# Performance work log

Hardware: AMD Instinct MI355X
Metric: run time of the kernel (lower is better)

The kernel has to match this reference:

```python
import jax, jax.numpy as jnp
from jax import lax
import numpy as np

D_MODEL = 1024
BATCH = 4
SEQ = 8192
DEPTH = 1

MEM_LEN = 256
HEAD_DIM = 64
NSA_HEADS = 8
NSA_KV_HEADS = 2
NSA_GROUP = NSA_HEADS // NSA_KV_HEADS
SB_HEADS = 8
MIX_WIDTH = (NSA_HEADS + SB_HEADS) * HEAD_DIM
CMP_LEN = 32
CMP_STRIDE = 16
CMP_HIDDEN = 256
SEL_BLOCK = 64
SEL_TOPK = 16
WINDOW = 512
Q_BLOCK = 128
ROT_DIM = HEAD_DIM // 4
ROPE_THETA = 500000.0
MEM_HEADS = 4
D_FF = 2816
NORM_EPS = 1e-6
NEG = -1e30
FORCE_SCORE = 1e4

KV_W = NSA_KV_HEADS * HEAD_DIM
IN_SPLITS = [NSA_HEADS * HEAD_DIM, KV_W, KV_W, KV_W, KV_W, KV_W, KV_W, NSA_HEADS * 3,
             SB_HEADS * HEAD_DIM, SB_HEADS * HEAD_DIM, SB_HEADS * HEAD_DIM]
IN_COLS = sum(IN_SPLITS)


def rms_norm(x, g):
    x32 = x.astype(jnp.float32)
    y = x32 * lax.rsqrt(jnp.mean(x32 * x32, axis=-1, keepdims=True) + NORM_EPS)
    return (y * g.astype(jnp.float32)).astype(x.dtype)


def rope_angles(pos):
    freqs = ROPE_THETA ** (-jnp.arange(0, ROT_DIM, 2, dtype=jnp.float32) / ROT_DIM)
    return pos.astype(jnp.float32)[..., None] * freqs


def apply_rope(x, ang):
    half = ROT_DIM // 2
    x1, x2, xp = x[..., :half], x[..., half:ROT_DIM], x[..., ROT_DIM:]
    c = jnp.cos(ang).astype(x.dtype)
    s = jnp.sin(ang).astype(x.dtype)
    return jnp.concatenate([x1 * c - x2 * s, x2 * c + x1 * s, xp], axis=-1)


def masked_softmax(s, mask):
    s = jnp.where(mask, s.astype(jnp.float32), NEG)
    m = jnp.max(s, axis=-1, keepdims=True)
    p = jnp.where(mask, jnp.exp(s - m), 0.0)
    return p / jnp.maximum(jnp.sum(p, axis=-1, keepdims=True), 1e-30)


def swiglu(h, wg, wu, wd):
    return (jax.nn.silu(h @ wg) * (h @ wu)) @ wd


def overlap_matrix(n_cmp, n_sel):
    cs = np.arange(n_cmp)[:, None] * CMP_STRIDE
    ss = np.arange(n_sel)[None, :] * SEL_BLOCK
    ov = np.minimum(cs + CMP_LEN, ss + SEL_BLOCK) - np.maximum(cs, ss)
    return jnp.asarray(np.clip(ov, 0, None).astype(np.float32) / CMP_LEN)


def compress(t, pe, w1, w2):
    B, H, T, dk = t.shape
    ratio = CMP_LEN // CMP_STRIDE
    n_chunks = T // CMP_STRIDE
    n_cmp = n_chunks - ratio + 1
    chunks = t.reshape(B, H, n_chunks, CMP_STRIDE, dk)
    blocks = jnp.concatenate([chunks[:, :, r:r + n_cmp] for r in range(ratio)], axis=3)
    blocks = blocks + pe
    flat = blocks.reshape(B, H, n_cmp, CMP_LEN * dk)
    return jax.nn.gelu(flat @ w1) @ w2


def nsa_mixer(q, k_cmp, v_cmp, k_sel, v_sel, k_win, v_win, gates, pos,
              pe_k, w1_k, w2_k, pe_v, w1_v, w2_v, g_q, g_kc, g_ks, g_kw):
    B, T = q.shape[:2]
    dk = HEAD_DIM
    scale = dk ** -0.5
    ang = rope_angles(pos)
    q = q.reshape(B, T, NSA_KV_HEADS, NSA_GROUP, dk).transpose(0, 2, 3, 1, 4)
    q = apply_rope(rms_norm(q, g_q), ang[:, None, None])

    def heads(t):
        return t.reshape(B, T, NSA_KV_HEADS, dk).transpose(0, 2, 1, 3)

    n_cmp = (T - CMP_LEN) // CMP_STRIDE + 1
    cmp_end = jnp.arange(n_cmp) * CMP_STRIDE + CMP_LEN - 1
    ang_c = rope_angles(pos[:, cmp_end])
    kc = apply_rope(rms_norm(compress(heads(k_cmp), pe_k, w1_k, w2_k), g_kc), ang_c[:, None])
    vc = compress(heads(v_cmp), pe_v, w1_v, w2_v)
    n_sel = T // SEL_BLOCK
    top_n = min(SEL_TOPK, n_sel)
    ks_blocks = apply_rope(rms_norm(heads(k_sel), g_ks), ang[:, None]).reshape(B, NSA_KV_HEADS, n_sel, SEL_BLOCK, dk)
    vs_blocks = heads(v_sel).reshape(B, NSA_KV_HEADS, n_sel, SEL_BLOCK, dk)
    w_ov = overlap_matrix(n_cmp, n_sel)
    pad = ((0, 0), (0, 0), (WINDOW, 0), (0, 0))
    kw_pad = jnp.pad(apply_rope(rms_norm(heads(k_win), g_kw), ang[:, None]), pad)
    vw_pad = jnp.pad(heads(v_win), pad)
    gates = jax.nn.sigmoid(gates.reshape(B, T, NSA_KV_HEADS, NSA_GROUP, 3).transpose(0, 2, 3, 1, 4))

    bi = jnp.arange(B)[:, None, None, None]
    hi = jnp.arange(NSA_KV_HEADS)[None, :, None, None]
    jblk = jnp.arange(n_sel)

    def block_fn(i):
        s0 = i * Q_BLOCK
        tq = s0 + jnp.arange(Q_BLOCK)
        qb = lax.dynamic_slice_in_dim(q, s0, Q_BLOCK, axis=3)
        gb = lax.dynamic_slice_in_dim(gates, s0, Q_BLOCK, axis=3)
        m_c = cmp_end[None, :] <= tq[:, None]
        p_c = masked_softmax(jnp.einsum('bhgqd,bhnd->bhgqn', qb, kc) * scale, m_c)
        o_c = jnp.einsum('bhgqn,bhnd->bhgqd', p_c, vc)
        imp = jnp.einsum('bhgqn,nj->bhqj', p_c, w_ov)
        cur = tq // SEL_BLOCK
        valid = jblk[None, :] * SEL_BLOCK <= tq[:, None]
        forced = (jblk[None, :] == 0) | (jblk[None, :] == cur[:, None]) | (jblk[None, :] == cur[:, None] - 1)
        score = jnp.where(valid & forced, FORCE_SCORE, jnp.where(valid, imp, -1.0))
        _, idx = lax.top_k(score, top_n)
        ksb = ks_blocks[bi, hi, idx].reshape(B, NSA_KV_HEADS, Q_BLOCK, top_n * SEL_BLOCK, dk)
        vsb = vs_blocks[bi, hi, idx].reshape(B, NSA_KV_HEADS, Q_BLOCK, top_n * SEL_BLOCK, dk)
        kpos = (idx[..., None] * SEL_BLOCK + jnp.arange(SEL_BLOCK)).reshape(B, NSA_KV_HEADS, Q_BLOCK, -1)
        m_s = (kpos <= tq[:, None])[:, :, None]
        p_s = masked_softmax(jnp.einsum('bhgqd,bhqkd->bhgqk', qb, ksb) * scale, m_s)
        o_s = jnp.einsum('bhgqk,bhqkd->bhgqd', p_s, vsb)
        kwb = lax.dynamic_slice_in_dim(kw_pad, s0, Q_BLOCK + WINDOW, axis=2)
        vwb = lax.dynamic_slice_in_dim(vw_pad, s0, Q_BLOCK + WINDOW, axis=2)
        kpos_w = s0 - WINDOW + jnp.arange(Q_BLOCK + WINDOW)
        diff = tq[:, None] - kpos_w[None, :]
        m_w = (kpos_w[None, :] >= 0) & (diff >= 0) & (diff < WINDOW)
        p_w = masked_softmax(jnp.einsum('bhgqd,bhkd->bhgqk', qb, kwb) * scale, m_w)
        o_w = jnp.einsum('bhgqk,bhkd->bhgqd', p_w, vwb)
        o = gb[..., 0:1] * o_c + gb[..., 1:2] * o_s + gb[..., 2:3] * o_w
        return o.astype(q.dtype)

    out = lax.map(block_fn, jnp.arange(T // Q_BLOCK))
    return out.transpose(1, 0, 4, 2, 3, 5).reshape(B, T, NSA_HEADS * dk)


def stick_breaking(q, k, v):
    B, T = q.shape[:2]
    dk = HEAD_DIM
    scale = dk ** -0.5

    def heads(t):
        return t.reshape(B, T, SB_HEADS, dk).transpose(0, 2, 1, 3)

    q, k, v = heads(q), heads(k), heads(v)
    kpos = jnp.arange(T)

    def block_fn(i):
        s0 = i * Q_BLOCK
        tq = s0 + jnp.arange(Q_BLOCK)
        qb = lax.dynamic_slice_in_dim(q, s0, Q_BLOCK, axis=2)
        z = jnp.einsum('bhqd,bhkd->bhqk', qb, k).astype(jnp.float32) * scale
        mask = kpos[None, :] < tq[:, None]
        log_rem = jnp.where(mask, jax.nn.log_sigmoid(-z), 0.0)
        suffix = lax.cumsum(log_rem, axis=3, reverse=True) - log_rem
        a = jnp.where(mask, jnp.exp(jax.nn.log_sigmoid(z) + suffix), 0.0)
        return jnp.einsum('bhqk,bhkd->bhqd', a, v).astype(q.dtype)

    out = lax.map(block_fn, jnp.arange(T // Q_BLOCK))
    return out.transpose(1, 0, 3, 2, 4).reshape(B, T, SB_HEADS * dk)


def memory_cross_attention(h, mem_n, wq, wk, wv, wo, g_q, g_k):
    B, T = h.shape[:2]
    M = mem_n.shape[1]
    q = rms_norm((h @ wq).reshape(B, T, MEM_HEADS, HEAD_DIM), g_q)
    k = rms_norm((mem_n @ wk).reshape(B, M, MEM_HEADS, HEAD_DIM), g_k)
    v = (mem_n @ wv).reshape(B, M, MEM_HEADS, HEAD_DIM)
    s = jnp.einsum('bqhd,bkhd->bhqk', q, k).astype(jnp.float32) * HEAD_DIM ** -0.5
    p = jax.nn.softmax(s, axis=-1)
    o = jnp.einsum('bhqk,bkhd->bqhd', p, v).astype(h.dtype).reshape(B, T, MEM_HEADS * HEAD_DIM)
    return o @ wo


def setup_inputs(seed: int = 0) -> dict:
    key = jax.random.key(seed)
    ks = iter(jax.random.split(key, 40))

    def dense(shape, fan_in):
        return jax.random.normal(next(ks), (DEPTH,) + shape, jnp.float32) * fan_in ** -0.5

    def gain(n):
        return 1.0 + 0.05 * jax.random.normal(next(ks), (DEPTH, n), jnp.float32)

    x = jax.random.normal(next(ks), (BATCH, SEQ, D_MODEL), jnp.float32)
    mem = jax.random.normal(next(ks), (BATCH, MEM_LEN, D_MODEL), jnp.float32)
    start = jax.random.randint(next(ks), (BATCH, 1), 0, 4096, dtype=jnp.int32)
    positions = (start + jnp.arange(SEQ, dtype=jnp.int32)[None, :]).astype(jnp.int32)
    return {
        "x": x, "mem": mem, "positions": positions,
        "ffn1_norm": gain(D_MODEL),
        "ffn1_wg": dense((D_MODEL, D_FF), D_MODEL),
        "ffn1_wu": dense((D_MODEL, D_FF), D_MODEL),
        "ffn1_wd": dense((D_FF, D_MODEL), D_FF),
        "mix_norm": gain(D_MODEL),
        "w_in": dense((D_MODEL, IN_COLS), D_MODEL),
        "nsa_q_norm": gain(HEAD_DIM),
        "nsa_kc_norm": gain(HEAD_DIM),
        "nsa_ks_norm": gain(HEAD_DIM),
        "nsa_kw_norm": gain(HEAD_DIM),
        "cmp_pos_k": 0.1 * jax.random.normal(next(ks), (DEPTH, CMP_LEN, HEAD_DIM), jnp.float32),
        "cmp_w1_k": dense((CMP_LEN * HEAD_DIM, CMP_HIDDEN), CMP_LEN * HEAD_DIM),
        "cmp_w2_k": dense((CMP_HIDDEN, HEAD_DIM), CMP_HIDDEN),
        "cmp_pos_v": 0.1 * jax.random.normal(next(ks), (DEPTH, CMP_LEN, HEAD_DIM), jnp.float32),
        "cmp_w1_v": dense((CMP_LEN * HEAD_DIM, CMP_HIDDEN), CMP_LEN * HEAD_DIM),
        "cmp_w2_v": dense((CMP_HIDDEN, HEAD_DIM), CMP_HIDDEN),
        "w_out": dense((MIX_WIDTH, D_MODEL), MIX_WIDTH),
        "mem_x_norm": gain(D_MODEL),
        "mem_kv_norm": gain(D_MODEL),
        "mem_wq": dense((D_MODEL, MEM_HEADS * HEAD_DIM), D_MODEL),
        "mem_wk": dense((D_MODEL, MEM_HEADS * HEAD_DIM), D_MODEL),
        "mem_wv": dense((D_MODEL, MEM_HEADS * HEAD_DIM), D_MODEL),
        "mem_q_norm": gain(HEAD_DIM),
        "mem_k_norm": gain(HEAD_DIM),
        "mem_wo": dense((MEM_HEADS * HEAD_DIM, D_MODEL), MEM_HEADS * HEAD_DIM),
        "ffn2_norm": gain(D_MODEL),
        "ffn2_wg": dense((D_MODEL, D_FF), D_MODEL),
        "ffn2_wu": dense((D_MODEL, D_FF), D_MODEL),
        "ffn2_wd": dense((D_FF, D_MODEL), D_FF),
    }


def reference(x, mem, positions, ffn1_norm, ffn1_wg, ffn1_wu, ffn1_wd, mix_norm, w_in,
              nsa_q_norm, nsa_kc_norm, nsa_ks_norm, nsa_kw_norm,
              cmp_pos_k, cmp_w1_k, cmp_w2_k, cmp_pos_v, cmp_w1_v, cmp_w2_v, w_out,
              mem_x_norm, mem_kv_norm, mem_wq, mem_wk, mem_wv, mem_q_norm, mem_k_norm, mem_wo,
# ... rest of the reference not shown
```

## Files before the change

### kernel.hip

```cpp
#include <hip/hip_runtime.h>
#include <hip/hip_cooperative_groups.h>
#include <cstdio>
#include <cstdint>
#include <cmath>
namespace cg = cooperative_groups;

constexpr int B_ = 4, T_ = 8192, D_ = 1024, NT = B_ * T_;
constexpr int MEM_ = 256, NMEM = B_ * MEM_;
constexpr int FF = 2816, INC = 2840, INP = 3072;
constexpr int NCMP = 511;
constexpr float EPS = 1e-6f;
constexpr float Q_SCALE = 0.125f * 1.4426950408889634f;
constexpr int NTHR = 512, NWV = 8;
constexpr int C_QN = 0, C_KC = 512, C_VC = 640, C_KS = 768, C_VS = 896, C_KW = 1024, C_VW = 1152, C_GT = 1280, C_QS = 1304, C_KSB = 1816, C_VSB = 2328;

constexpr size_t MiB = (size_t)1 << 20;
constexpr size_t WS_CTL = 0;
constexpr size_t WS_WGU1 = 1 * MiB, WS_WD1 = 12 * MiB, WS_WGU2 = 18 * MiB, WS_WD2 = 29 * MiB;
constexpr size_t WS_WIN = 35 * MiB, WS_WOUT = 41 * MiB, WS_WMQ = 43 * MiB, WS_WMKV = 43 * MiB + MiB / 2, WS_WMO = 44 * MiB + MiB / 2;
constexpr size_t WS_WC1K = 45 * MiB, WS_WC1V = 46 * MiB;
constexpr size_t WS_ROPEC = 47 * MiB, WS_ROPES = 48 * MiB;
constexpr size_t WS_GATES = 49 * MiB;
constexpr size_t WS_IDX = 52 * MiB;
constexpr size_t WS_SELM = 64 * MiB;
// ... 476 lines not shown
            __builtin_amdgcn_fence(__ATOMIC_ACQUIRE, "agent");
            xb_add(&bar[XB_XGEN(b.x)], 1u);
            asm volatile("s_waitcnt vmcnt(0)" ::: "memory");
        } else {
            if (old == gen * nloc) {
                __builtin_amdgcn_fence(__ATOMIC_RELEASE, "agent");
                asm volatile("s_waitcnt vmcnt(0)" ::: "memory"); }
            __builtin_amdgcn_fence(__ATOMIC_ACQUIRE, "agent");
            XB_SPIN(xb_ld(&bar[XB_XGEN(b.x)]) == gen, bar);
            asm volatile("s_waitcnt vmcnt(0)" ::: "memory");
        }
    }
    __syncthreads();
}


template <class RowMap>
__device__ __forceinline__ void transpose_item(const float* W, int K, int N, bf16* WT, LAS float* scr, int item2, int lane, const RowMap& rowmap, const float* gk = nullptr) {
    const int nblk = (N + 31) / 32; const int c4 = lane & 7, c = lane & 7;
    typedef float f4v __attribute__((ext_vector_type(4)));
    f4v v[2][8];
#pragma unroll
    for (int q = 0; q < 2; ++q) { const int item = 2 * item2 + q, kb = item / nblk, nb = item % nblk, k0 = 64 * kb, n0 = 32 * nb; const bool okn = n0 + 4 * c4 < N;
#pragma unroll
        for (int i = 0; i < 8; ++i) { const int kk = 8 * i + (lane >> 3);
            v[q][i] = (f4v){0.f, 0.f, 0.f, 0.f};
            if (okn) v[q][i] = __builtin_nontemporal_load((const f4v*)(W + (size_t)(k0 + kk) * N + n0 + 4 * c4)); } }
#pragma unroll
    for (int q = 0; q < 2; ++q) { const int item = 2 * item2 + q, kb = item / nblk, k0 = 64 * kb; LAS float* sc = scr + q * (64 * 33);
#pragma unroll
        for (int i = 0; i < 8; ++i) { const int kk = 8 * i + (lane >> 3); f4v t = v[q][i];
            if (gk) t = t * gk[k0 + kk];
            LAS float* d = sc + kk * 33 + 4 * c4; d[0] = t[0]; d[1] = t[1]; d[2] = t[2]; d[3] = t[3]; } }
    asm volatile("s_waitcnt lgkmcnt(0)" ::: "memory");
#pragma unroll
    for (int q = 0; q < 2; ++q) { const int item = 2 * item2 + q, kb = item / nblk, nb = item % nblk, k0 = 64 * kb, n0 = 32 * nb; const LAS float* sc = scr + q * (64 * 33);
#pragma unroll
        for (int j = 0; j < 4; ++j) { const int n = (lane >> 3) + 8 * j; const LAS float* sp = sc + (8 * c) * 33 + n;
            v4u o; o.x = pk2(sp[0 * 33], sp[1 * 33]); o.y = pk2(sp[2 * 33], sp[3 * 33]); o.z = pk2(sp[4 * 33], sp[5 * 33]); o.w = pk2(sp[6 * 33], sp[7 * 33]);
            if (n0 + n < N) *(v4u*)(WT + (size_t)rowmap(n0 + n) * K + k0 + 8 * c) = o; } }
    asm volatile("s_waitcnt lgkmcnt(0)" ::: "memory");
}
struct RmGate { __device__ int operator()(int n) const { return (n >> 7) * 256 + (n & 127); } };
struct RmUp { __device__ int operator()(int n) const { return (n >> 7) * 256 + 128 + (n & 127); } };
struct RmOff { int off; __device__ int operator()(int n) const { return n + off; } };
struct RmMemHead { __device__ int operator()(int n) const { return colmap_head(n >> 6, n & 63); } };
struct RmWin { __device__ int operator()(int n) const {
    if (n < C_KC) { const int h = n >> 6, d = n & 63; return (h >> 2) * 256 + colmap_rope(h & 3, d); }
    if (n < C_VC) return 3 * 256 + (n - C_KC);
    if (n < C_KS) return 3 * 256 + 128 + (n - C_VC);
    if (n < C_VS) { const int k = n - C_KS; return 2 * 256 + colmap_rope(k >> 6, k & 63); }
    if (n < C_KW) return 4 * 256 + (n - C_VS);
    if (n < C_VW) { const int k = n - C_KW; return 2 * 256 + colmap_rope(2 + (k >> 6), k & 63); }
    if (n < C_GT) return 4 * 256 + 128 + (n - C_VW);
    if (n < C_QS) return 5 * 256 + (n - C_GT);
    if (n < C_KSB) return 6 * 256 + (n - C_QS);
    if (n < C_VSB) return 8 * 256 + (n - C_KSB);
    return 10 * 256 + (n - C_VSB);
} };
__device__ __forceinline__ void ph_rmsnorm_bf16(const float* X, const float* g, bf16* O, int rows, float* rms_out = nullptr) {
    const int lane = tid_() & 63, wv = tid_() >> 6; const int S = gridDim.x * NWV;
    typedef float f4v __attribute__((ext_vector_type(4)));
    for (int r0 = blockIdx.x * NWV + wv; r0 < rows; r0 += 4 * S) {
        f4v v[4][4];
#pragma unroll
        for (int q = 0; q < 4; ++q) { const int r = r0 + q * S;
            if (r < rows) {
#pragma unroll
                for (int j = 0; j < 4; ++j) v[q][j] = __builtin_nontemporal_load((const f4v*)(X + (size_t)r * D_) + lane + 64 * j); } }
#pragma unroll
        for (int q = 0; q < 4; ++q) { const int r = r0 + q * S;
            if (r < rows) {
                float ss = 0.f;
#pragma unroll
                for (int j = 0; j < 4; ++j) ss += v[q][j][0] * v[q][j][0] + v[q][j][1] * v[q][j][1] + v[q][j][2] * v[q][j][2] + v[q][j][3] * v[q][j][3];
                const float ms = wave_sum(ss) * (1.f / D_) + EPS, rs = rsqrtf(ms);
                if (rms_out && lane == 0) rms_out[r] = sqrtf(ms);
                unsigned long long* o8 = (unsigned long long*)(O + (size_t)r * D_);
#pragma unroll
                for (int j = 0; j < 4; ++j) { const float4 gg = ((const float4*)g)[lane + 64 * j];
                    o8[lane + 64 * j] = (unsigned long long)pk2(v[q][j][0] * rs * gg.x, v[q][j][1] * rs * gg.y) | ((unsigned long long)pk2(v[q][j][2] * rs * gg.z, v[q][j][3] * rs * gg.w) << 32); } } }
    }
}
__device__ __forceinline__ void ph_prologue(const Params& p, LAS unsigned char* lds) {
    const int lane = tid_() & 63, wv = tid_() >> 6;
    LAS float* scr = (LAS float*)(lds + wv * 17408);
    constexpr int I_G = (D_ / 64) * (FF / 32) / 2, I_D = (FF / 64) * (D_ / 32) / 2, I_IN = (D_ / 64) * ((INC + 31) / 32) / 2, I_OUT = (D_ / 64) * (D_ / 32) / 2, I_M = (D_ / 64) * (256 / 32) / 2, I_MO = (256 / 64) * (D_ / 32) / 2, I_C1 = (2048 / 64) * (256 / 32) / 2;
    static_assert(((D_ / 64) * ((INC + 31) / 32)) % 2 == 0 && ((FF / 32) % 2) == 0, "items go in pairs");
    constexpr int NITEMS = 4 * I_G + 2 * I_D + I_IN + I_OUT + 3 * I_M + I_MO + 2 * I_C1;
    unsigned char* ws = p.ws;
    for (int it = blockIdx.x * NWV + wv; it < NITEMS; it += gridDim.x * NWV) {
        int r = it;
        if (r < I_G) { transpose_item(p.in[4], D_, FF, (bf16*)(ws + WS_WGU1), scr, r, lane, RmGate()); continue; } r -= I_G;
        if (r < I_G) { transpose_item(p.in[5], D_, FF, (bf16*)(ws + WS_WGU1), scr, r, lane, RmUp()); continue; } r -= I_G;
        if (r < I_D) { transpose_item(p.in[6], FF, D_, (bf16*)(ws + WS_WD1), scr, r, lane, RmOff{0}); continue; } r -= I_D;
        if (r < I_G) { transpose_item(p.in[29], D_, FF, (bf16*)(ws + WS_WGU2), scr, r, lane, RmGate(), p.in[28]); continue; } r -= I_G;
        if (r < I_G) { transpose_item(p.in[30], D_, FF, (bf16*)(ws + WS_WGU2), scr, r, lane, RmUp(), p.in[28]); continue; } r -= I_G;
        if (r < I_D) { transpose_item(p.in[31], FF, D_, (bf16*)(ws + WS_WD2), scr, r, lane, RmOff{0}); continue; } r -= I_D;
        if (r < I_IN) { transpose_item(p.in[8], D_, INC, (bf16*)(ws + WS_WIN), scr, r, lane, RmWin(), p.in[7]); continue; } r -= I_IN;
        if (r < I_OUT) { transpose_item(p.in[19], D_, D_, (bf16*)(ws + WS_WOUT), scr, r, lane, RmOff{0}); continue; } r -= I_OUT;
        if (r < I_M) { transpose_item(p.in[22], D_, 256, (bf16*)(ws + WS_WMQ), scr, r, lane, RmMemHead(), p.in[20]); continue; } r -= I_M;
        if (r < I_M) { transpose_item(p.in[23], D_, 256, (bf16*)(ws + WS_WMKV), scr, r, lane, RmMemHead()); continue; } r -= I_M;
        if (r < I_M) { transpose_item(p.in[24], D_, 256, (bf16*)(ws + WS_WMKV), scr, r, lane, RmOff{256}); continue; } r -= I_M;
        if (r < I_MO) { transpose_item(p.in[27], 256, D_, (bf16*)(ws + WS_WMO), scr, r, lane, RmOff{0}); continue; } r -= I_MO;
        if (r < I_C1) { transpose_item(p.in[14], 2048, 256, (bf16*)(ws + WS_WC1K), scr, r, lane, RmOff{0}); continue; } r -= I_C1;
        transpose_item(p.in[17], 2048, 256, (bf16*)(ws + WS_WC1V), scr, r, lane, RmOff{0});
    }
    float* rc = (float*)(ws + WS_ROPEC); float* rs = (float*)(ws + WS_ROPES);
    for (int i = blockIdx.x * NTHR + tid_(); i < NT * 8; i += gridDim.x * NTHR) {
        const float ang = (float)p.pos[i >> 3] * ROPE_FREQ[i & 7];
        float s, c; sincos_acc(ang, s, c); rc[i] = c; rs[i] = s;
    }
    for (int i = blockIdx.x * NTHR + tid_(); i < 3 * NT; i += gridDim.x * NTHR) ((float*)(ws + WS_ROWSQ))[i] = 0.f;
    if (blockIdx.x < 64) {
        const int i = tid_(), kv = i >> 8, j = i & 255; const float* pe = kv ? p.in[16] : p.in[13]; const float* w1 = kv ? p.in[17] : p.in[14];
        float a = 0.f;
#pragma unroll 8
        for (int k = 32 * blockIdx.x; k < 32 * blockIdx.x + 32; ++k) a = fmaf(pe[k], w1[(size_t)k * 256 + j], a);
        ((float*)(ws + WS_BIASP))[blockIdx.x * 512 + i] = a;
    }
    for (int i = blockIdx.x * NTHR + tid_(); i < 2 * 64 * 256; i += gridDim.x * NTHR) { const int kv = i >> 14, n = (i >> 8) & 63, k = i & 255; ((bf16*)(ws + WS_W2T))[i] = (bf16)f2bf((kv ? p.in[18] : p.in[15])[k * 64 + n]); }
    if (blockIdx.x == 1 && tid_() < 64) {
        const int l_ = tid_(); float* gm = (float*)(ws + WS_GMAX);
        const float m0 = wave_max(fabsf(p.in[9][l_])), m1 = wave_max(fabsf(p.in[10][l_])), m2 = wave_max(fabsf(p.in[11][l_])), m3 = wave_max(fabsf(p.in[12][l_])), m4 = wave_max(fabsf(p.in[25][l_])), m5 = wave_max(fabsf(p.in[26][l_]));
        if (l_ == 0) { gm[0] = m0; gm[1] = m1; gm[2] = m2; gm[3] = m3; gm[4] = m4; gm[5] = m5; } }
    if (blockIdx.x == 0 && tid_() < 64) { float* gt = (float*)(ws + WS_GTAB); gt[tid_()] = p.in[9][tid_()]; gt[64 + tid_()] = p.in[11][tid_()]; gt[128 + tid_()] = p.in[12][tid_()]; }
    ph_rmsnorm_bf16(p.in[1], p.in[21], (bf16*)(ws + WS_XN) + (size_t)NT * D_, NMEM);
    ph_rmsnorm_bf16(p.in[0], p.in[3], (bf16*)(ws + WS_XN), NT, (float*)(ws + WS_RMS1));
}

__device__ __forceinline__ void ph_bias_finish(const Params& p) {
    if (blockIdx.x == 0) { const int i = tid_(); const float* part = (const float*)(p.ws + WS_BIASP); float a = 0.f;
#pragma unroll 8
        for (int b = 0; b < 64; ++b) a += part[b * 512 + i];
        ((float*)(p.ws + WS_BIASC))[i] = a; }
}

__device__ __forceinline__ void ph_cmp2(const Params& p) {
    const bf16* HC = (const bf16*)(p.ws + WS_HC);
    const float* rc = (const float*)(p.ws + WS_ROPEC); const float* rs = (const float*)(p.ws + WS_ROPES);
    const int lane = tid_() & 63, wv = tid_() >> 6;
    for (int it = blockIdx.x * NWV + wv; it < 2 * 8 * NCMP; it += gridDim.x * NWV) {
        const int kv = it / (8 * NCMP), rem = it % (8 * NCMP), bh = rem / NCMP, n = rem % NCMP, b = bh >> 1;
        const float* w2 = kv ? p.in[18] : p.in[15];
        const bf16* h = HC + ((size_t)(kv * 8 + bh) * 512 + n) * 256;
        float acc = 0.f;
        for (int jj = 0; jj < 256; ++jj) acc = fmaf(bf2f(h[jj]), w2[jj * 64 + lane], acc);
        if (kv) { ((bf16*)(p.ws + WS_VCB))[((size_t)bh * 512 + n) * 64 + lane] = (bf16)f2bf(acc); continue; }
        const float r = rsqrtf(wave_sum(acc * acc) * (1.f / 64.f) + EPS);
        float y = acc * r * p.in[10][lane];
        const float yp = shx<8>(y);
        const int m = b * T_ + 16 * n + 31;
        if (lane < 16) { const float c = rc[m * 8 + (lane & 7)], s = rs[m * 8 + (lane & 7)]; y = (lane < 8) ? (y * c - yp * s) : (y * c + yp * s); }
        ((bf16*)(p.ws + WS_KCB))[((size_t)bh * 512 + n) * 64 + lane] = (bf16)f2bf(y);
    }
}

namespace fa {
typedef short bf16x8 __attribute__((ext_vector_type(8)));
typedef short s16x4 __attribute__((ext_vector_type(4)));
typedef float f32x16 __attribute__((ext_vector_type(16)));
typedef short v4i16_t __attribute__((ext_vector_type(4)));
typedef LAS const char* lptr;
typedef float f32x4v __attribute__((ext_vector_type(4)));
__device__ __forceinline__ int crow(int r, int hi) { return (r & 3) + 8 * (r >> 2) + 4 * hi; }
__device__ __forceinline__ unsigned cvtpk(float lo, float hi) { unsigned r; asm volatile("v_cvt_pk_bf16_f32 %0, %1, %2" : "=v"(r) : "v"(lo), "v"(hi)); return r; }
__device__ __forceinline__ unsigned wave_or(unsigned v) {
    int x = (int)v; x |= shxi<1>(x); x |= shxi<2>(x); x |= shxi<4>(x); x |= shxi<8>(x); x |= shxi<16>(x); x |= shxi<32>(x);
    return (unsigned)__builtin_amdgcn_readfirstlane(x);
}
struct KVRegs { v4u k, v; };
__device__ __forceinline__ void kv_load(KVRegs& r, const bf16* Kg, const bf16* Vg, int ldk, int ldv, int tid) {
    r.k = *(const v4u*)(Kg + (size_t)(tid >> 3) * ldk + (tid & 7) * 8);
    r.v = *(const v4u*)(Vg + (size_t)(tid >> 3) * ldv + (tid & 7) * 8);
}
__device__ __forceinline__ void kv_store(const KVRegs& r, LAS char* Kb, LAS char* Vb, int tid) {
    const int key = tid >> 3, c = tid & 7;
    *(LAS v4u*)(Kb + c * 1024 + ((key ^ c) * 16)) = r.k;
    *(LAS v4u*)(Vb + (c >> 2) * 4096 + key * 64 + (((c & 3) * 16) ^ (((key >> 2) & 1) << 5))) = r.v;
}
__device__ __forceinline__ void qk_tile(f32x16& p0, f32x16& p1, lptr Kb, const bf16x8 (&qf)[4], int r32, int hi) {
    lptr kb = Kb + hi * 1024;
    f32x16 a = {}, b = {};
#pragma unroll
    for (int d0 = 0; d0 < 4; ++d0) {
        const int ko = (r32 ^ (2 * d0 + hi)) * 16;
        const bf16x8 b0 = *(LAS const bf16x8*)(kb + d0 * 2048 + ko), b1 = *(LAS const bf16x8*)(kb + d0 * 2048 + 512 + ko);
        a = __builtin_amdgcn_mfma_f32_32x32x16_bf16(b0, qf[d0], a, 0, 0, 0);
        b = __builtin_amdgcn_mfma_f32_32x32x16_bf16(b1, qf[d0], b, 0, 0, 0);
    }
// ... 217 lines not shown
                for (int t8 = 0; t8 < 8; ++t8) {
                    if (((cmask >> (8 * t8)) & 1ull) == 0ull) continue;
                    const LAS float* row = IMP + (8 * w + t8) * IMPS;
                    const int j0 = lane, j1 = lane + 64;
                    const bool c0 = j0 >= 1 && j0 <= cur - 2, c1 = j1 <= cur - 2;
                    const unsigned u0 = c0 ? __float_as_uint(row[j0 - 1]) : 0u, u1 = c1 ? __float_as_uint(row[j1 - 1]) : 0u;
                    unsigned thr = 0u;
#pragma unroll 1
                    for (int bit = 30; bit >= 0; --bit) {
                        const unsigned cd = thr | (1u << bit);
                        const int cnt = __popcll(__ballot(u0 >= cd)) + __popcll(__ballot(u1 >= cd));
                        if (cnt >= need) thr = cd;
                    }
                    const bool g0 = c0 && u0 > thr, g1 = c1 && u1 > thr, e0 = c0 && u0 == thr, e1 = c1 && u1 == thr;
                    const int rem = need - (__popcll(__ballot(g0)) + __popcll(__ballot(g1)));
                    const unsigned long long b0 = __ballot(e0), b1 = __ballot(e1);
                    bool s0 = g0 || (e0 && __popcll(b0 & ltmask) < rem);
                    bool s1 = g1 || (e1 && __popcll(b0) + __popcll(b1 & ltmask) < rem);
                    s0 = s0 || (j0 <= cur && (j0 == 0 || j0 == cur || j0 == cur - 1));
                    s1 = s1 || (j1 <= cur && (j1 == cur || j1 == cur - 1));
                    const unsigned long long mlo = __ballot(s0), mhi = __ballot(s1);
                    if (lane == 0) { v4u mk; mk.x = (unsigned)mlo; mk.y = (unsigned)(mlo >> 32); mk.z = (unsigned)mhi; mk.w = (unsigned)(mhi >> 32);
                        asm volatile("s_waitcnt vmcnt(0)" ::: "memory");
                        *(v4u*)(SELM + ((size_t)bh * T_ + t0 + 8 * w + t8) * 4) = mk; }
                }
            }
        }
    }
}

#define TOF_SB(n) (ktop - (n))
namespace fa {
template <bool MASK>
__device__ __forceinline__ void sb_tile(f32x16& p0, f32x16& p1, float& Rl, int tq, int kb, int hi) {
    f32x16 l0, l1;
#pragma unroll
    for (int r = 0; r < 16; ++r) {
        float c0 = __builtin_amdgcn_rcpf(1.0f + __builtin_amdgcn_exp2f(p0[r])), c1 = __builtin_amdgcn_rcpf(1.0f + __builtin_amdgcn_exp2f(p1[r]));
        if (MASK) { const int k0 = kb + (r & 3) + 8 * (r >> 2); c0 = k0 < tq ? c0 : 1.0f; c1 = k0 + 32 < tq ? c1 : 1.0f; }
        l0[r] = c0; l1[r] = c1;
    }
    float tot[8], pto[8];
#pragma unroll
    for (int k = 0; k < 8; ++k) { const f32x16& X = (k >> 2) ? l1 : l0; const int r0 = 4 * (k & 3); tot[k] = (X[r0] * X[r0 + 1]) * (X[r0 + 2] * X[r0 + 3]); pto[k] = shx<32>(tot[k]); }
    float above = Rl;
#pragma unroll
    for (int k = 7; k >= 0; --k) {
        f32x16& X = (k >> 2) ? l1 : l0; f32x16& Z = (k >> 2) ? p1 : p0; const int r0 = 4 * (k & 3);
        const float ab = hi == 0 ? above * pto[k] : above;
        const float x3 = X[r0 + 3], x2 = X[r0 + 2], x1 = X[r0 + 1], x0 = X[r0];
        const float f3 = ab, f2 = f3 * x3, f1 = f2 * x2, f0 = f1 * x1;
        Z[r0 + 3] = f3 - f3 * x3; Z[r0 + 2] = f2 - f2 * x2; Z[r0 + 1] = f1 - f1 * x1; Z[r0] = f0 - f0 * x0;
        above *= tot[k] * pto[k];
    }
    Rl = above;
}
}
#define BODY_SB \
{ \
            int alld = 1; \
_Pragma("unroll") \
            for (int i = 0; i < 8; ++i) alld &= flags[((it - 1) & 1) * 8 + i]; \
            if (alld) { stop_ = true; } \
            else { \
            const int kt = j; \
            if (!done && 64 * kt <= trow + 30) { \
                f32x16 p0, p1; qk_tile(p0, p1, Kb, qf, r32, hi); \
                const int kb = 64 * kt + 4 * hi; \
                if (64 * kt + 63 >= trow) sb_tile<true>(p0, p1, R, tq, kb, hi); else sb_tile<false>(p0, p1, R, tq, kb, hi); \
                v4u pw[4]; pack_p(pw, p0, p1); \
                pv_tile(o, Vb, pw, lane, hi); \
                done = __all(R < 8.5e-27f) || kt == 0; \
            } \
            if (lane == 0) flags[(it & 1) * 8 + w] = done ? 1 : 0; \
        } }
__device__ __forceinline__ void ph_sb_fast(const Params& p, float* ldsf) {
    using namespace fa;
    LAS char* L = (LAS char*)ldsf;
    const int tid = tid_(), lane = tid & 63, w = __builtin_amdgcn_readfirstlane(tid >> 6), r32 = lane & 31, hi = lane >> 5, hsel = w >> 2;
    volatile LAS int* flags = (volatile LAS int*)(L + 65536);
    const bf16* QS = (const bf16*)(p.ws + WS_QS); bf16* MIX = (bf16*)(p.ws + WS_MIX);
    int it = 0;
    unsigned* qhead = (unsigned*)(p.ws + WS_CTL) + CW_SBQ;
    int unext = 0;
    if (tid == 0) unext = (int)__hip_atomic_fetch_add(qhead, 1u, __ATOMIC_RELAXED, __HIP_MEMORY_SCOPE_AGENT);
    for (;;) {
        if (tid == 0) flags[16] = unext;
        FA_BAR();
        const int u = flags[16];
        if (u >= 1024) break;
        if (tid == 0) unext = (int)__hip_atomic_fetch_add(qhead, 1u, __ATOMIC_RELAXED, __HIP_MEMORY_SCOPE_AGENT);
        const int bhp = u >> 6, tl = u & 63, b = bhp >> 2, hp = bhp & 3, t0 = tl * 128, h = 2 * hp + hsel, trow = t0 + 32 * (w & 3);
        const bf16* Kg0 = (const bf16*)(p.ws + WS_KSB) + (size_t)(b * 8 + 2 * hp) * T_ * 64; const bf16* Vg0 = (const bf16*)(p.ws + WS_VSB) + (size_t)(b * 8 + 2 * hp) * T_ * 64;
        const int tq = trow + r32, m = b * T_ + tq;
        bf16x8 qf[4];
#pragma unroll
        for (int d0 = 0; d0 < 4; ++d0) qf[d0] = *(const bf16x8*)(QS + (size_t)m * 512 + h * 64 + 16 * d0 + 8 * hi);
        f32x16 o[2] = {f32x16{}, f32x16{}};
        float R = 1.0f; bool done = false;
        const int ktop = (t0 + 126) >> 6, cnt = ktop + 1;
        if (lane == 0) { flags[w] = 0; flags[8 + w] = 0; }
        {
            KVRegs kq[2][2]; bool stop_ = false;
#pragma unroll
            for (int k_ = 0; k_ < 2; ++k_) if (k_ < cnt) { const int jj = ktop - k_;
#pragma unroll
                for (int hh = 0; hh < 2; ++hh) kv_load(kq[k_][hh], Kg0 + (size_t)hh * T_ * 64 + (size_t)jj * 4096, Vg0 + (size_t)hh * T_ * 64 + (size_t)jj * 4096, 64, 64, tid); }
#pragma unroll 1
            for (int n_ = 0; n_ < cnt && !stop_; n_ += 2) {
#pragma unroll
                for (int k_ = 0; k_ < 2; ++k_) { if (n_ + k_ < cnt && !stop_) {
                    const int j = ktop - (n_ + k_);
                    LAS char* Sb = L + (it & 1) * 32768; ++it;
#pragma unroll
                    for (int hh = 0; hh < 2; ++hh) kv_store(kq[k_][hh], Sb + hh * 16384, Sb + hh * 16384 + 8192, tid);
                    FA_BAR();
                    if (n_ + k_ + 2 < cnt) { const int jn = ktop - (n_ + k_ + 2);
#pragma unroll
                        for (int hh = 0; hh < 2; ++hh) kv_load(kq[k_][hh], Kg0 + (size_t)hh * T_ * 64 + (size_t)jn * 4096, Vg0 + (size_t)hh * T_ * 64 + (size_t)jn * 4096, 64, 64, tid); }
                    LAS char* Kb = Sb + hsel * 16384; LAS char* Vb = Kb + 8192;
                    BODY_SB
                } }
            }
        }
#pragma unroll
        for (int r = 0; r < 16; ++r) {
            const size_t mo = (size_t)(b * T_ + trow + crow(r, hi));
#pragma unroll
            for (int d0 = 0; d0 < 2; ++d0) MIX[mo * D_ + 512 + h * 64 + 32 * d0 + r32] = (bf16)f2bf(o[d0][r]);
        }
        FA_BAR();
    }
}

#define BODY_MEM \
{ \
            f32x16 p0, p1; qk_tile(p0, p1, Kb, qf, r32, hi); \
            float ls = 0.f; \
_Pragma("unroll") \
            for (int r = 0; r < 16; ++r) { const float e0 = __builtin_amdgcn_exp2f(p0[r] - M2), e1 = __builtin_amdgcn_exp2f(p1[r] - M2); p0[r] = e0; p1[r] = e1; ls += e0 + e1; } \
            l += ls; \
            v4u pw[4]; pack_p(pw, p0, p1); \
            pv_tile(o, Vb, pw, lane, hi); \
        }
__device__ __forceinline__ void ph_memattn_fast(const Params& p, float* ldsf) {
    using namespace fa;
    LAS char* L = (LAS char*)ldsf;
    const int tid = tid_(), lane = tid & 63, w = __builtin_amdgcn_readfirstlane(tid >> 6), r32 = lane & 31, hi = lane >> 5;
    LAS float* wsf = (LAS float*)(L + 32768) + w * 64;
    const bf16* QM = (const bf16*)(p.ws + WS_QMEM); bf16* OM = (bf16*)(p.ws + WS_OMEM);
    const float* gmax = (const float*)(p.ws + WS_GMAX); const float M2 = fminf(8.08f * gmax[4] * gmax[5], 40.f) * 1.4426950408889634f;
    int it = 0;
    for (int u = blockIdx.x; u < 512; u += gridDim.x) {
        const int tl = u & 31, h = (u >> 5) & 3, b = u >> 7, t0 = tl * 256;
        const bf16* Kg = (const bf16*)(p.ws + WS_KMEM) + (size_t)b * MEM_ * 256 + h * 64; const bf16* Vg = (const bf16*)(p.ws + WS_VMEM) + (size_t)b * MEM_ * 256 + h * 64;
        const int m = b * T_ + t0 + 32 * w + r32;
        bf16x8 qf[4];
#pragma unroll
        for (int d0 = 0; d0 < 4; ++d0) qf[d0] = *(const bf16x8*)(QM + (size_t)m * 256 + h * 64 + 16 * d0 + 8 * hi);
        f32x16 o[2] = {f32x16{}, f32x16{}}; float l = 0.f;
        KV_PIPE_D(4, 4, TOF_ID, Kg, Vg, 256, 256, 64 * 256, 64 * 256, BODY_MEM);
        l += shx<32>(l);
        LDS_FENCE();
        if (hi == 0) wsf[r32] = 1.0f / l;
        LDS_FENCE();
        store_tile_bf16((LAS float*)(L + 36864) + w * 2048, o, wsf, lane, r32, hi, OM + (size_t)(b * T_ + t0 + 32 * w) * 256 + h * 64, 4 * 256, 256);
    }
}

namespace fa {
__device__ __forceinline__ void qk_tile_m(f32x16& p0, f32x16& p1, lptr Kb, const bf16x8 (&qf)[4], int r32, int hi, const f32x16& negm) {
    lptr kb = Kb + hi * 1024;
    f32x16 a, b;
#pragma unroll
// ... 194 lines not shown
#pragma unroll
        for (int blk = 0; blk < 2; ++blk) { const bf16x8 wa = *(const bf16x8*)(w2t + (size_t)(32 * blk + r32) * 256 + 16 * ks + 8 * hi);
            acc[blk] = __builtin_amdgcn_mfma_f32_32x32x16_bf16(wa, hb, acc[blk], 0, 0, 0); }
    }
    const int bh = row >> 9, n = row & 511, b = bh >> 1;
    if (n >= NCMP) return;
    if (kv) {
        bf16* dst = (bf16*)(p.ws + WS_VCB) + ((size_t)bh * 512 + n) * 64;
#pragma unroll
        for (int blk = 0; blk < 2; ++blk)
#pragma unroll
            for (int rq = 0; rq < 4; ++rq) { v2u q; q.x = cvtpk(acc[blk][4 * rq], acc[blk][4 * rq + 1]); q.y = cvtpk(acc[blk][4 * rq + 2], acc[blk][4 * rq + 3]); *(v2u*)(dst + 32 * blk + 8 * rq + 4 * hi) = q; }
        return;
    }
    float ss = 0.f;
#pragma unroll
    for (int blk = 0; blk < 2; ++blk)
#pragma unroll
        for (int r = 0; r < 16; ++r) ss += acc[blk][r] * acc[blk][r];
    ss += shx<32>(ss);
    const float rr = rsqrtf(ss * (1.f / 64.f) + EPS);
    const float* g = p.in[10];
#pragma unroll
    for (int blk = 0; blk < 2; ++blk)
#pragma unroll
        for (int rq = 0; rq < 4; ++rq) { const f32x4v gg = *(const f32x4v*)(g + 32 * blk + 8 * rq + 4 * hi);
#pragma unroll
            for (int i = 0; i < 4; ++i) acc[blk][4 * rq + i] *= rr * gg[i]; }
    {
        const int m = b * T_ + 16 * n + 31;
        const f32x4v c4 = *(const f32x4v*)((const float*)(p.ws + WS_ROPEC) + (size_t)m * 8 + 4 * hi), s4 = *(const f32x4v*)((const float*)(p.ws + WS_ROPES) + (size_t)m * 8 + 4 * hi);
#pragma unroll
        for (int i = 0; i < 4; ++i) { const float y0 = acc[0][i], y1 = acc[0][4 + i]; acc[0][i] = y0 * c4[i] - y1 * s4[i]; acc[0][4 + i] = y1 * c4[i] + y0 * s4[i]; }
    }
    bf16* dst = (bf16*)(p.ws + WS_KCB) + ((size_t)bh * 512 + n) * 64;
#pragma unroll
    for (int blk = 0; blk < 2; ++blk)
#pragma unroll
        for (int rq = 0; rq < 4; ++rq) { v2u q; q.x = cvtpk(acc[blk][4 * rq], acc[blk][4 * rq + 1]); q.y = cvtpk(acc[blk][4 * rq + 2], acc[blk][4 * rq + 3]); *(v2u*)(dst + 32 * blk + 8 * rq + 4 * hi) = q; }
}
__device__ __forceinline__ void ph_gemm_cmp1(const Params& p, float* lds) {
    float* biasw = (float*)(p.ws + WS_BIASW) + (size_t)(blockIdx.x & 31) * 256;
    if (blockIdx.x < 32) {
        const int j = tid_();
        if (j < 256) { const float* part = (const float*)(p.ws + WS_BIASP) + (blockIdx.x >= 16 ? 256 : 0) + j; float a = 0.f;
#pragma unroll
            for (int b = 0; b < 64; ++b) a += part[b * 512];
            biasw[j] = a; }
        asm volatile("s_waitcnt vmcnt(0)" ::: "memory"); __syncthreads();
    }
    {   pg8::Gemm g{(const bf16*)(p.ws + WS_KCR), (const bf16*)(p.ws + WS_WC1K), 4096, 256, 2048, 1024}; pg8::OffsetOrder S{(int)blockIdx.x, 0, 16, 1};
        pg8::EpiCmp1 E{(bf16*)(p.ws + WS_HC), biasw};
        pg8::gemm_phase<pg8::EpiCmp1, pg8::OffsetOrder, true, true>(LDS3, g, S, E);
        if ((int)blockIdx.x < 16) { __syncthreads(); cmp2_panel(p, 0, (int)blockIdx.x); } }
    {   pg8::Gemm g{(const bf16*)(p.ws + WS_VCR), (const bf16*)(p.ws + WS_WC1V), 4096, 256, 2048, 1024}; pg8::OffsetOrder S{(int)blockIdx.x, 16, 16, 1};
        pg8::EpiCmp1 E{(bf16*)(p.ws + WS_HC) + (size_t)4096 * 256, biasw};
        pg8::gemm_phase<pg8::EpiCmp1, pg8::OffsetOrder, true, true>(LDS3, g, S, E);
        if ((int)blockIdx.x >= 16 && (int)blockIdx.x < 32) { __syncthreads(); cmp2_panel(p, 1, (int)blockIdx.x - 16); } }
}
__device__ __forceinline__ void ph_gemm_memq(const Params& p, float* lds) {
    {   pg8::Gemm g{(const bf16*)(p.ws + WS_XN), (const bf16*)(p.ws + WS_WMQ), NT, 256, D_, D_}; pg8::StaticOrder S; S.init(NT, 256, gridDim.x, blockIdx.x);
        pg8::EpiHeadNorm E{(bf16*)(p.ws + WS_QMEM), nullptr, p.in[25], Q_SCALE, (const float*)(p.ws + WS_ROWSQ) + NT};
        pg8::gemm_phase<pg8::EpiHeadNorm, pg8::StaticOrder, true, true>(LDS3, g, S, E); }
    {   pg8::Gemm g{(const bf16*)(p.ws + WS_XN) + (size_t)NT * D_, (const bf16*)(p.ws + WS_WMKV), NMEM, 512, D_, D_}; pg8::OffsetOrder S{(int)blockIdx.x, 128, 4, 2};
        pg8::EpiHeadNorm E{(bf16*)(p.ws + WS_KMEM), (bf16*)(p.ws + WS_VMEM), p.in[26], 1.0f, nullptr};
        pg8::gemm_phase<pg8::EpiHeadNorm, pg8::OffsetOrder, true, true>(LDS3, g, S, E); }
}

#ifndef PROBE_ABL
#define PROBE_ABL 2
#endif
constexpr int NPH = 19;
__device__ __forceinline__ void run_phase(const Params& p, float* lds, int ph) {
    unsigned char* ws = p.ws;
    switch (ph) {
    case 0: ph_prologue(p, LDS3); break;
    case 1: ph_gemm_gu(lds, (const bf16*)(ws + WS_XN), (const bf16*)(ws + WS_WGU1), (bf16*)(ws + WS_ACT), nullptr); break;
    case 2: ph_gemm_resid<true, 0, true, false, false>(lds, (const bf16*)(ws + WS_ACT), (const bf16*)(ws + WS_WD1), FF, p.in[0], p.out, ws, p.in[3]); break;
    case 4: ph_gemm_win(p, lds); break;
    case 5: ph_gemm_cmp1(p, lds); ph_sb_fast(p, lds); break;
    case 7: ph_nsa_cmp_fast<0>(p, lds); break;
    case 8: ph_nsa_selwin6(p, lds); break;
    case 11: ph_gemm_resid<true, 1, false, true, false>(lds, (const bf16*)(ws + WS_MIX), (const bf16*)(ws + WS_WOUT), D_, p.out, p.out, ws); break;
    case 13: ph_gemm_memq(p, lds); break;
    case 14: ph_memattn_fast(p, lds); break;
    case 15: ph_gemm_resid<true, 2, false, true, false>(lds, (const bf16*)(ws + WS_OMEM), (const bf16*)(ws + WS_WMO), 256, p.out, p.out, ws); break;
    case 17: ph_gemm_gu(lds, (const bf16*)(ws + WS_XN), (const bf16*)(ws + WS_WGU2), (bf16*)(ws + WS_ACT), (const float*)(ws + WS_ROWSQ) + 2 * NT); break;
    case 18: ph_gemm_resid<false, 0, true, true, true>(lds, (const bf16*)(ws + WS_ACT), (const bf16*)(ws + WS_WD2), FF, p.out, p.out, ws); break;
    default: break;
    }
}
#ifndef PROBE_MASK
#define PROBE_MASK 0u
#endif
typedef const __attribute__((address_space(4))) Params* KargPtr;
#if defined(__HIP_DEVICE_COMPILE__)
#define PHASE(i) do { KargPtr pp = (KargPtr)__builtin_amdgcn_kernarg_segment_ptr(); asm volatile("" : "+s"(pp)); Params q; _Pragma("unroll") for (int k_ = 0; k_ < 32; ++k_) q.in[k_] = pp->in[k_]; q.pos = pp->pos; q.out = pp->out; q.ws = pp->ws; run_phase(q, lds, i); } while (0)
#else
#define PHASE(i) do { run_phase(p, lds, i); } while (0)
#endif
constexpr int LDS_BYTES = 163840, LDS_BARST = LDS_BYTES - 64;
__global__ void __launch_bounds__(NTHR, 2) mega(Params p) {
    extern __shared__ __attribute__((aligned(16))) float lds[];
    volatile LAS unsigned* barst = (volatile LAS unsigned*)((LAS unsigned char*)lds + LDS_BARST);
    if (tid_() < 16) barst[tid_()] = 0u;
    __syncthreads();
    XcdBarrier bar = xcd_barrier_post((unsigned*)(p.ws + WS_CTL), barst);
    if (tid_() == 0) {
        unsigned* ctl = (unsigned*)(p.ws + WS_CTL); const unsigned x = xb_xcc_id() & 7u;
        const unsigned rank = __hip_atomic_fetch_add(ctl + CW_XRANK + 64 * x, 1u, __ATOMIC_RELAXED, __HIP_MEMORY_SCOPE_AGENT);
        if (blockIdx.x < 256) __hip_atomic_store(ctl + CW_VCU + blockIdx.x, x * 32u + (rank & 31u), __ATOMIC_RELAXED, __HIP_MEMORY_SCOPE_AGENT);
    }
#define SEAM() xcd_barrier(bar)
    if (p.ws == nullptr) __builtin_amdgcn_s_sleep(1);
    PHASE(0); SEAM();
    PHASE(1); SEAM();
    PHASE(2); SEAM();
    PHASE(4); SEAM();
    PHASE(5); SEAM();
    PHASE(7);
    asm volatile("s_waitcnt vmcnt(0)" ::: "memory"); __syncthreads();
    PHASE(8); SEAM();
    PHASE(11); SEAM();
    PHASE(13); SEAM();
    PHASE(14); SEAM();
    PHASE(15); SEAM();
    PHASE(17); SEAM();
    PHASE(18);
#undef SEAM
}

extern "C" void kernel_launch(void* const* d_in, const int* in_sizes, int n_in, void* d_out, int out_size, void* d_ws, size_t ws_size, hipStream_t stream) {
    if (n_in != 32 || ws_size < WS_NEED) { fprintf(stderr, "kernel_launch: unexpected n_in %d or ws_size %zu (need %zu)\n", n_in, ws_size, (size_t)WS_NEED); return; }
    Params p{};
    for (int i = 0; i < 32; ++i) p.in[i] = (const float*)d_in[i];
    p.pos = (const int*)d_in[2]; p.out = (float*)d_out; p.ws = (unsigned char*)d_ws;
    static int grid_blocks = 0;
    if (!grid_blocks) {
        int dev = 0, cus = 0, per_cu = 0;
        (void)hipGetDevice(&dev);
        (void)hipDeviceGetAttribute(&cus, hipDeviceAttributeMultiprocessorCount, dev);
        (void)hipFuncSetAttribute((const void*)mega, hipFuncAttributeMaxDynamicSharedMemorySize, LDS_BYTES);
        (void)hipOccupancyMaxActiveBlocksPerMultiprocessor(&per_cu, (const void*)mega, NTHR, LDS_BYTES);
        if (per_cu < 1) per_cu = 1;
        grid_blocks = cus * per_cu;
    }
    (void)hipMemsetAsync((char*)d_ws + WS_CTL, 0, 65536, stream);
    void* args[] = {&p};
    hipError_t e = hipLaunchCooperativeKernel((const void*)mega, dim3(grid_blocks), dim3(NTHR), args, LDS_BYTES, stream);
    if (e != hipSuccess) fprintf(stderr, "cooperative launch failed: %s (grid %d)\n", hipGetErrorString(e), grid_blocks);
}
```

Before: 1.969 ms.

## Defer FFN2 weight conversion into mem-Q phase on idle blocks

The FFN2 weight transpose/bf16 conversion items move out of the prologue and into phase 13, where blocks beyond the first 136 (which presumably run the memory-Q GEMM) do the conversion concurrently. This shortens the prologue's critical path by overlapping weight prep with a phase that leaves blocks idle. Separately, the stick-breaking work-queue prefetch of the next item index is removed, so each fetch_add now happens right before the barrier. That simplifies the queue but exposes the atomic latency on every iteration.

Result: no change. 1.933 ms (-1.8%).

```diff
diff --git a/kernel.hip b/kernel.hip
--- a/kernel.hip
+++ b/kernel.hip
@@ -582,30 +582,41 @@
                     o8[lane + 64 * j] = (unsigned long long)pk2(v[q][j][0] * rs * gg.x, v[q][j][1] * rs * gg.y) | ((unsigned long long)pk2(v[q][j][2] * rs * gg.z, v[q][j][3] * rs * gg.w) << 32); } } }
     }
 }
+struct ConvItems {
+    static constexpr int I_G = (D_ / 64) * (FF / 32) / 2, I_D = (FF / 64) * (D_ / 32) / 2, I_IN = (D_ / 64) * ((INC + 31) / 32) / 2, I_OUT = (D_ / 64) * (D_ / 32) / 2, I_M = (D_ / 64) * (256 / 32) / 2, I_MO = (256 / 64) * (D_ / 32) / 2, I_C1 = (2048 / 64) * (256 / 32) / 2;
+    static constexpr int NITEMS = 4 * I_G + 2 * I_D + I_IN + I_OUT + 3 * I_M + I_MO + 2 * I_C1;
+    static constexpr int FFN2_LO = 2 * I_G + I_D, FFN2_HI = 4 * I_G + 2 * I_D;
+};
+__device__ __forceinline__ void conv_item(const Params& p, unsigned char* ws, LAS float* scr, int lane, int r) {
+    constexpr int I_G = ConvItems::I_G, I_D = ConvItems::I_D, I_IN = ConvItems::I_IN, I_OUT = ConvItems::I_OUT, I_M = ConvItems::I_M, I_MO = ConvItems::I_MO, I_C1 = ConvItems::I_C1;
+    static_assert(((D_ / 64) * ((INC + 31) / 32)) % 2 == 0 && ((FF / 32) % 2) == 0, "items go in pairs");
+    if (r < I_G) { transpose_item(p.in[4], D_, FF, (bf16*)(ws + WS_WGU1), scr, r, lane, RmGate()); return; } r -= I_G;
+    if (r < I_G) { transpose_item(p.in[5], D_, FF, (bf16*)(ws + WS_WGU1), scr, r, lane, RmUp()); return; } r -= I_G;
+    if (r < I_D) { transpose_item(p.in[6], FF, D_, (bf16*)(ws + WS_WD1), scr, r, lane, RmOff{0}); return; } r -= I_D;
+    if (r < I_G) { transpose_item(p.in[29], D_, FF, (bf16*)(ws + WS_WGU2), scr, r, lane, RmGate(), p.in[28]); return; } r -= I_G;
+    if (r < I_G) { transpose_item(p.in[30], D_, FF, (bf16*)(ws + WS_WGU2), scr, r, lane, RmUp(), p.in[28]); return; } r -= I_G;
+    if (r < I_D) { transpose_item(p.in[31], FF, D_, (bf16*)(ws + WS_WD2), scr, r, lane, RmOff{0}); return; } r -= I_D;
+    if (r < I_IN) { transpose_item(p.in[8], D_, INC, (bf16*)(ws + WS_WIN), scr, r, lane, RmWin(), p.in[7]); return; } r -= I_IN;
+    if (r < I_OUT) { transpose_item(p.in[19], D_, D_, (bf16*)(ws + WS_WOUT), scr, r, lane, RmOff{0}); return; } r -= I_OUT;
+    if (r < I_M) { transpose_item(p.in[22], D_, 256, (bf16*)(ws + WS_WMQ), scr, r, lane, RmMemHead(), p.in[20]); return; } r -= I_M;
+    if (r < I_M) { transpose_item(p.in[23], D_, 256, (bf16*)(ws + WS_WMKV), scr, r, lane, RmMemHead()); return; } r -= I_M;
+    if (r < I_M) { transpose_item(p.in[24], D_, 256, (bf16*)(ws + WS_WMKV), scr, r, lane, RmOff{256}); return; } r -= I_M;
+    if (r < I_MO) { transpose_item(p.in[27], 256, D_, (bf16*)(ws + WS_WMO), scr, r, lane, RmOff{0}); return; } r -= I_MO;
+    if (r < I_C1) { transpose_item(p.in[14], 2048, 256, (bf16*)(ws + WS_WC1K), scr, r, lane, RmOff{0}); return; } r -= I_C1;
+    transpose_item(p.in[17], 2048, 256, (bf16*)(ws + WS_WC1V), scr, r, lane, RmOff{0});
+}
+__device__ __forceinline__ void ph_conv_ffn2(const Params& p, LAS unsigned char* lds, int first, int count) {
+    const int c = (int)blockIdx.x - first; if (c < 0 || c >= count) return;
+    const int lane = tid_() & 63, wv = tid_() >> 6;
+    LAS float* scr = (LAS float*)(lds + wv * 17408);
+    for (int r = ConvItems::FFN2_LO + c * NWV + wv; r < ConvItems::FFN2_HI; r += count * NWV) conv_item(p, p.ws, scr, lane, r);
+}
 __device__ __forceinline__ void ph_prologue(const Params& p, LAS unsigned char* lds) {
     const int lane = tid_() & 63, wv = tid_() >> 6;
     LAS float* scr = (LAS float*)(lds + wv * 17408);
-    constexpr int I_G = (D_ / 64) * (FF / 32) / 2, I_D = (FF / 64) * (D_ / 32) / 2, I_IN = (D_ / 64) * ((INC + 31) / 32) / 2, I_OUT = (D_ / 64) * (D_ / 32) / 2, I_M = (D_ / 64) * (256 / 32) / 2, I_MO = (256 / 64) * (D_ / 32) / 2, I_C1 = (2048 / 64) * (256 / 32) / 2;
-    static_assert(((D_ / 64) * ((INC + 31) / 32)) % 2 == 0 && ((FF / 32) % 2) == 0, "items go in pairs");
-    constexpr int NITEMS = 4 * I_G + 2 * I_D + I_IN + I_OUT + 3 * I_M + I_MO + 2 * I_C1;
     unsigned char* ws = p.ws;
-    for (int it = blockIdx.x * NWV + wv; it < NITEMS; it += gridDim.x * NWV) {
-        int r = it;
-        if (r < I_G) { transpose_item(p.in[4], D_, FF, (bf16*)(ws + WS_WGU1), scr, r, lane, RmGate()); continue; } r -= I_G;
-        if (r < I_G) { transpose_item(p.in[5], D_, FF, (bf16*)(ws + WS_WGU1), scr, r, lane, RmUp()); continue; } r -= I_G;
-        if (r < I_D) { transpose_item(p.in[6], FF, D_, (bf16*)(ws + WS_WD1), scr, r, lane, RmOff{0}); continue; } r -= I_D;
-        if (r < I_G) { transpose_item(p.in[29], D_, FF, (bf16*)(ws + WS_WGU2), scr, r, lane, RmGate(), p.in[28]); continue; } r -= I_G;
-        if (r < I_G) { transpose_item(p.in[30], D_, FF, (bf16*)(ws + WS_WGU2), scr, r, lane, RmUp(), p.in[28]); continue; } r -= I_G;
-        if (r < I_D) { transpose_item(p.in[31], FF, D_, (bf16*)(ws + WS_WD2), scr, r, lane, RmOff{0}); continue; } r -= I_D;
-        if (r < I_IN) { transpose_item(p.in[8], D_, INC, (bf16*)(ws + WS_WIN), scr, r, lane, RmWin(), p.in[7]); continue; } r -= I_IN;
-        if (r < I_OUT) { transpose_item(p.in[19], D_, D_, (bf16*)(ws + WS_WOUT), scr, r, lane, RmOff{0}); continue; } r -= I_OUT;
-        if (r < I_M) { transpose_item(p.in[22], D_, 256, (bf16*)(ws + WS_WMQ), scr, r, lane, RmMemHead(), p.in[20]); continue; } r -= I_M;
-        if (r < I_M) { transpose_item(p.in[23], D_, 256, (bf16*)(ws + WS_WMKV), scr, r, lane, RmMemHead()); continue; } r -= I_M;
-        if (r < I_M) { transpose_item(p.in[24], D_, 256, (bf16*)(ws + WS_WMKV), scr, r, lane, RmOff{256}); continue; } r -= I_M;
-        if (r < I_MO) { transpose_item(p.in[27], 256, D_, (bf16*)(ws + WS_WMO), scr, r, lane, RmOff{0}); continue; } r -= I_MO;
-        if (r < I_C1) { transpose_item(p.in[14], 2048, 256, (bf16*)(ws + WS_WC1K), scr, r, lane, RmOff{0}); continue; } r -= I_C1;
-        transpose_item(p.in[17], 2048, 256, (bf16*)(ws + WS_WC1V), scr, r, lane, RmOff{0});
-    }
+    constexpr int NP0 = ConvItems::NITEMS - (ConvItems::FFN2_HI - ConvItems::FFN2_LO);
+    for (int it = blockIdx.x * NWV + wv; it < NP0; it += gridDim.x * NWV) conv_item(p, ws, scr, lane, it < ConvItems::FFN2_LO ? it : it + (ConvItems::FFN2_HI - ConvItems::FFN2_LO));
     float* rc = (float*)(ws + WS_ROPEC); float* rs = (float*)(ws + WS_ROPES);
     for (int i = blockIdx.x * NTHR + tid_(); i < NT * 8; i += gridDim.x * NTHR) {
         const float ang = (float)p.pos[i >> 3] * ROPE_FREQ[i & 7];
@@ -989,14 +1000,11 @@
     const bf16* QS = (const bf16*)(p.ws + WS_QS); bf16* MIX = (bf16*)(p.ws + WS_MIX);
     int it = 0;
     unsigned* qhead = (unsigned*)(p.ws + WS_CTL) + CW_SBQ;
-    int unext = 0;
-    if (tid == 0) unext = (int)__hip_atomic_fetch_add(qhead, 1u, __ATOMIC_RELAXED, __HIP_MEMORY_SCOPE_AGENT);
     for (;;) {
-        if (tid == 0) flags[16] = unext;
+        if (tid == 0) flags[16] = (int)__hip_atomic_fetch_add(qhead, 1u, __ATOMIC_RELAXED, __HIP_MEMORY_SCOPE_AGENT);
         FA_BAR();
         const int u = flags[16];
         if (u >= 1024) break;
-        if (tid == 0) unext = (int)__hip_atomic_fetch_add(qhead, 1u, __ATOMIC_RELAXED, __HIP_MEMORY_SCOPE_AGENT);
         const int bhp = u >> 6, tl = u & 63, b = bhp >> 2, hp = bhp & 3, t0 = tl * 128, h = 2 * hp + hsel, trow = t0 + 32 * (w & 3);
         const bf16* Kg0 = (const bf16*)(p.ws + WS_KSB) + (size_t)(b * 8 + 2 * hp) * T_ * 64; const bf16* Vg0 = (const bf16*)(p.ws + WS_VSB) + (size_t)(b * 8 + 2 * hp) * T_ * 64;
         const int tq = trow + r32, m = b * T_ + tq;
@@ -1357,7 +1365,7 @@
     case 7: ph_nsa_cmp_fast<0>(p, lds); break;
     case 8: ph_nsa_selwin6(p, lds); break;
     case 11: ph_gemm_resid<true, 1, false, true, false>(lds, (const bf16*)(ws + WS_MIX), (const bf16*)(ws + WS_WOUT), D_, p.out, p.out, ws); break;
-    case 13: ph_gemm_memq(p, lds); break;
+    case 13: ph_gemm_memq(p, lds); if (gridDim.x > 136u) ph_conv_ffn2(p, LDS3, 136, (int)gridDim.x - 136); else { __syncthreads(); ph_conv_ffn2(p, LDS3, 0, (int)gridDim.x); } break;
     case 14: ph_memattn_fast(p, lds); break;
     case 15: ph_gemm_resid<true, 2, false, true, false>(lds, (const bf16*)(ws + WS_OMEM), (const bf16*)(ws + WS_WMO), 256, p.out, p.out, ws); break;
     case 17: ph_gemm_gu(lds, (const bf16*)(ws + WS_XN), (const bf16*)(ws + WS_WGU2), (bf16*)(ws + WS_ACT), (const float*)(ws + WS_ROWSQ) + 2 * NT); break;
```
